# Kernel tuning notes

Hardware: AMD Instinct MI355X
Metric: run time of the kernel (lower is better)

The kernel has to match this reference:

```python
import math
import jax, jax.numpy as jnp
from jax import lax


D_MODEL = 1024
BATCH = 8
SEQ = 2048
DEPTH = 4

N_A_LAYERS = DEPTH // 2
N_B_LAYERS = DEPTH - N_A_LAYERS
POOL_WINDOWS = (2, 4, 8, 16)
N_POOL_GROUPS = len(POOL_WINDOWS)
POOL_GROUP = D_MODEL // N_POOL_GROUPS
HEAD_DIM = 64
N_HEADS = D_MODEL // HEAD_DIM
MOBA_BLOCK = 256
MOBA_TOPK = 3
Q_BLOCK = 128
NUM_BUCKETS = 32
MAX_DISTANCE = 128
D_FF = -(-8 * D_MODEL // (3 * 256)) * 256
EPS = 1e-6


def rmsnorm(x, g):
    xf = x.astype(jnp.float32)
    y = xf * lax.rsqrt(jnp.mean(xf * xf, axis=-1, keepdims=True) + EPS)
    return (y * g.astype(jnp.float32)).astype(x.dtype)


def pool_mixer(h, w, scale):
    B, T, D = h.shape
    hf = h.astype(jnp.float32)
    csum = jnp.concatenate([jnp.zeros((B, 1, D), jnp.float32), jnp.cumsum(hf, axis=1)], axis=1)
    t = jnp.arange(T)
    outs = []
    for g, win in enumerate(POOL_WINDOWS):
        sl = slice(g * POOL_GROUP, (g + 1) * POOL_GROUP)
        start = jnp.maximum(t + 1 - win, 0)
        cnt = (t + 1 - start).astype(jnp.float32)
        window_sum = csum[:, 1:, sl] - jnp.take(csum[:, :, sl], start, axis=1)
        outs.append(window_sum / cnt[None, :, None] - hf[:, :, sl])
    d = jnp.stack(outs, axis=2).astype(h.dtype)
    y = jnp.einsum('btgc,gce->btge', d, w).reshape(B, T, D)
    return y * scale


def swiglu(h, w_gate_up, w_down):
    gu = h @ w_gate_up
    gate, up = jnp.split(gu, 2, axis=-1)
    return (jax.nn.silu(gate) * up) @ w_down


def rel_bucket(n):
    max_exact = NUM_BUCKETS // 2
    nf = jnp.maximum(n, max_exact).astype(jnp.float32)
    large = max_exact + (jnp.log(nf / max_exact) / math.log(MAX_DISTANCE / max_exact)
                         * (NUM_BUCKETS - max_exact)).astype(jnp.int32)
    large = jnp.minimum(large, NUM_BUCKETS - 1)
    return jnp.where(n < max_exact, n, large)


def shared_kv(x, g, w_kv):
    B, T, D = x.shape
    h = rmsnorm(x, g)
    kv = h @ w_kv
    k, v = jnp.split(kv, 2, axis=-1)
    n_blocks = -(-T // MOBA_BLOCK)
    pad = n_blocks * MOBA_BLOCK - T

    def to_blocks(a):
        a = a.reshape(B, T, N_HEADS, HEAD_DIM).transpose(0, 2, 1, 3)
        a = jnp.pad(a, ((0, 0), (0, 0), (0, pad), (0, 0)))
        return a.reshape(B, N_HEADS, n_blocks, MOBA_BLOCK, HEAD_DIM)

    k_blocks = to_blocks(k)
    v_blocks = to_blocks(v)
    k_mean = jnp.mean(k_blocks.astype(jnp.float32), axis=3).astype(k_blocks.dtype)
    return k_blocks, v_blocks, k_mean


def moba_attention(q, k_blocks, v_blocks, k_mean, rel_bias):
    B, T = q.shape[0], q.shape[1]
    n_q = T // Q_BLOCK
    n_blocks = k_blocks.shape[2]
    topk = min(MOBA_TOPK, n_blocks)
    scale = HEAD_DIM ** -0.5
    h_idx = jnp.arange(N_HEADS)[:, None, None]
    bias_t = rel_bias.T.astype(jnp.float32)
    q_blocks = q.transpose(0, 2, 1, 3).reshape(B, N_HEADS, n_q, Q_BLOCK, HEAD_DIM)
    q_blocks = q_blocks.transpose(0, 2, 1, 3, 4).reshape(B * n_q, N_HEADS, Q_BLOCK, HEAD_DIM)
    b_idx = jnp.repeat(jnp.arange(B), n_q)
    qb_idx = jnp.tile(jnp.arange(n_q), B)
    j_blk = jnp.arange(MOBA_BLOCK)

    def step(args):
        qblk, b, qb = args
        kb = k_blocks[b]
        vb = v_blocks[b]
        km = k_mean[b]
        qs = qb * Q_BLOCK
        own = qs // MOBA_BLOCK
        qpos = qs + jnp.arange(Q_BLOCK)
        gate = jnp.einsum('hqd,hnd->hqn', qblk, km).astype(jnp.float32)
        gate = jnp.where(jnp.arange(n_blocks)[None, None, :] < own, gate, -jnp.inf)
        _, sel = lax.top_k(gate, topk)
        sel_valid = jnp.arange(topk) < jnp.minimum(own, topk)
        k_sel = kb[h_idx, sel]
        v_sel = vb[h_idx, sel]
        s_sel = jnp.einsum('hqd,hqkjd->hqkj', qblk, k_sel).astype(jnp.float32) * scale
        kpos_sel = sel[..., None] * MOBA_BLOCK + j_blk
        k_own = lax.dynamic_index_in_dim(kb, own, axis=1, keepdims=False)
        v_own = lax.dynamic_index_in_dim(vb, own, axis=1, keepdims=False)
        s_own = jnp.einsum('hqd,hjd->hqj', qblk, k_own).astype(jnp.float32) * scale
        kpos_own = own * MOBA_BLOCK + j_blk
        L_sel = topk * MOBA_BLOCK
        s = jnp.concatenate([s_sel.reshape(N_HEADS, Q_BLOCK, L_sel), s_own], axis=-1)
        kpos = jnp.concatenate([kpos_sel.reshape(N_HEADS, Q_BLOCK, L_sel),
                                jnp.broadcast_to(kpos_own[None, None, :], (N_HEADS, Q_BLOCK, MOBA_BLOCK))], axis=-1)
        valid_sel = jnp.broadcast_to(sel_valid[None, None, :, None], (N_HEADS, Q_BLOCK, topk, MOBA_BLOCK)).reshape(N_HEADS, Q_BLOCK, L_sel)
        valid_own = jnp.broadcast_to(kpos_own[None, None, :] <= qpos[None, :, None], (N_HEADS, Q_BLOCK, MOBA_BLOCK))
        valid = jnp.concatenate([valid_sel, valid_own], axis=-1)
        bucket = rel_bucket(jnp.maximum(qpos[None, :, None] - kpos, 0))
        bias = bias_t[h_idx, bucket]
        s = jnp.where(valid, s + bias, -jnp.inf)
        p = jax.nn.softmax(s, axis=-1).astype(vb.dtype)
        p_sel = p[..., :L_sel].reshape(N_HEADS, Q_BLOCK, topk, MOBA_BLOCK)
        p_own = p[..., L_sel:]
        return (jnp.einsum('hqkj,hqkjd->hqd', p_sel, v_sel)
                + jnp.einsum('hqj,hjd->hqd', p_own, v_own))

    o = lax.map(step, (q_blocks, b_idx, qb_idx))
    o = o.reshape(B, n_q, N_HEADS, Q_BLOCK, HEAD_DIM).transpose(0, 1, 3, 2, 4)
    return o.reshape(B, T, D_MODEL)


def setup_inputs(seed: int = 0) -> dict:
    key = jax.random.key(seed)
    ks = jax.random.split(key, 14)
    f32 = jnp.float32
    nrm = lambda k, shape: jax.random.normal(k, shape, f32)
    x = nrm(ks[0], (BATCH, SEQ, D_MODEL))
    norm_mixer = 1.0 + 0.05 * nrm(ks[1], (DEPTH, D_MODEL))
    norm_ffn = 1.0 + 0.05 * nrm(ks[2], (DEPTH, D_MODEL))
    pool_w = nrm(ks[3], (N_A_LAYERS, N_POOL_GROUPS, POOL_GROUP, POOL_GROUP)) * POOL_GROUP ** -0.5
    pool_scale = 1.0 + 0.05 * nrm(ks[4], (N_A_LAYERS, D_MODEL))
    kv_norm = 1.0 + 0.05 * nrm(ks[5], (D_MODEL,))
    w_kv = nrm(ks[6], (D_MODEL, 2 * D_MODEL)) * D_MODEL ** -0.5
    w_q = nrm(ks[7], (N_B_LAYERS, D_MODEL, D_MODEL)) * D_MODEL ** -0.5
    w_o = nrm(ks[8], (N_B_LAYERS, D_MODEL, D_MODEL)) * D_MODEL ** -0.5
    rel_bias = 0.5 * nrm(ks[9], (NUM_BUCKETS, N_HEADS))
    w_gate_up = nrm(ks[10], (DEPTH, D_MODEL, 2 * D_FF)) * D_MODEL ** -0.5
    w_down = nrm(ks[11], (DEPTH, D_FF, D_MODEL)) * D_FF ** -0.5
    final_norm = 1.0 + 0.05 * nrm(ks[12], (D_MODEL,))
    return {'x': x, 'norm_mixer': norm_mixer, 'norm_ffn': norm_ffn, 'pool_w': pool_w,
            'pool_scale': pool_scale, 'kv_norm': kv_norm, 'w_kv': w_kv, 'w_q': w_q, 'w_o': w_o,
            'rel_bias': rel_bias, 'w_gate_up': w_gate_up, 'w_down': w_down, 'final_norm': final_norm}


def reference(x, norm_mixer, norm_ffn, pool_w, pool_scale, kv_norm, w_kv, w_q, w_o,
              rel_bias, w_gate_up, w_down, final_norm):
    B, T, D = x.shape
    k_blocks = v_blocks = k_mean = None
    for layer in range(DEPTH):
        if layer < N_A_LAYERS:
            x = x + pool_mixer(rmsnorm(x, norm_mixer[layer]), pool_w[layer], pool_scale[layer])
        else:
            j = layer - N_A_LAYERS
            if j == 0:
                k_blocks, v_blocks, k_mean = shared_kv(x, kv_norm, w_kv)
            h = rmsnorm(x, norm_mixer[layer])
            q = (h @ w_q[j]).reshape(B, T, N_HEADS, HEAD_DIM)
            o = moba_attention(q, k_blocks, v_blocks, k_mean, rel_bias)
            x = x + o @ w_o[j]
        x = x + swiglu(rmsnorm(x, norm_ffn[layer]), w_gate_up[layer], w_down[layer])
    return rmsnorm(x, final_norm)
```

## Files before the change

### kernel.hip

```cpp
#include <hip/hip_runtime.h>
#include <cstdio>
#include <cstdint>

#define LAS __attribute__((address_space(3)))
typedef unsigned short bf16_t;
typedef short bf16x8 __attribute__((ext_vector_type(8)));
typedef float f32x4 __attribute__((ext_vector_type(4)));
typedef unsigned u32x4 __attribute__((ext_vector_type(4)));
typedef unsigned u32x2 __attribute__((ext_vector_type(2)));
typedef float f32x2_t __attribute__((ext_vector_type(2)));
typedef __bf16 bf16x2_t __attribute__((ext_vector_type(2)));

constexpr int BATCH = 8, SEQ = 2048, D = 1024, M = BATCH * SEQ, DFF = 2816, NGU = 2 * DFF, NH = 16, HD = 64, NBLK = SEQ / 256;
constexpr float EPS = 1e-6f;
constexpr float QSCALE = 0.125f * 1.4426950408889634f;
constexpr float LOG2E = 1.4426950408889634f;

constexpr size_t MiB = 1u << 20;
constexpr size_t WS_CTL = 0;
constexpr size_t WS_KMP = 1 * MiB;
constexpr size_t WS_SS = 2 * MiB;
constexpr size_t WS_BIAS = 3 * MiB;
constexpr size_t WS_WPOOL = 4 * MiB;
constexpr size_t WS_WKVQ = 5 * MiB;
// ... 99 lines not shown
    const u32x2* xr = (const u32x2*)(XB + (size_t)row * D) + lane; f32x4* orow = (f32x4*)(out + (size_t)row * D) + lane; const f32x4* gr = (const f32x4*)g + lane;
#pragma unroll
    for (int j = 0; j < 4; ++j) { const u32x2 w = xr[64 * j]; const f32x4 gg = gr[64 * j]; const f32x4 v = (f32x4){bf_lo(w.x), bf_hi(w.x), bf_lo(w.y), bf_hi(w.y)}; orow[64 * j] = v * r * gg; }
}

struct Epi {
    const float* base; float* XF; bf16_t* XB; float* SS; bf16_t* ACT; bf16_t* Kb; bf16_t* Vb; bf16_t* Qb; float* KMP;
};
__device__ __forceinline__ float silu_mul(float g, float u) { return g * __builtin_amdgcn_rcpf(1.0f + __builtin_amdgcn_exp2f(g * -LOG2E)) * u; }

namespace pg8 {
#define PG8_LAS __attribute__((address_space(3)))
constexpr int BM = 256, BK = 64, HALF = 128, HTB = HALF * BK * 2  , STAGE_BYTES = 8 * HTB, NXCD = 8, WGM = 8;

#ifndef PG8_OLD_IMAGE
__host__ __device__ __forceinline__ int lds_byte(int r, int c) { return (r >> 3) * 1024 + (r & 7) * 128 + (((c >> 3) ^ ((r >> 1) & 7)) << 4) + (c & 7) * 2; }
__host__ __device__ __forceinline__ void stage_rc(int b, int& R, int& C) { const int st = b >> 10, sb = b & 1023, row = sb >> 7, chs = (sb >> 4) & 7; R = st * 8 + row; C = ((chs ^ ((R >> 1) & 7)) << 3) + ((sb & 15) >> 1); }
#else
__host__ __device__ __forceinline__ int lds_byte(int r, int c) { const int st = (r >> 4) * 2 + (c >> 5), rr = r & 15, cc = c & 31, ob = rr * 64 + cc * 2; return st * 1024 + (ob ^ (((ob >> 9) & 1) << 5)); }
__host__ __device__ __forceinline__ void stage_rc(int b, int& R, int& C) { const int st = b / 1024, sb = b % 1024, swz = sb ^ (((sb >> 9) & 1) << 5); R = (st >> 1) * 16 + swz / 64; C = (st & 1) * 32 + (swz % 64) / 2; }
#endif
__host__ __device__ __forceinline__ int perm32(int rho) { const int n = rho >> 4, i = rho & 15; return 8 * (i >> 2) + 4 * n + (i & 3); }

struct Unit { int pm, pn, hm, ui; };
struct Gemm { const bf16_t* A; const bf16_t* Bt; int lda; int K; int N; int a_pn_cols; };

struct StaticOrder {
    int nM, nN, nwg, G, c;
    __device__ void init(int M_, int N_, int G_, int c_) { nM = M_ / BM; nN = N_ / BM; nwg = nM * nN; G = G_; c = c_; }
    __device__ bool next(int i, Unit& u) const {
        const long L = (long)i * G + c; if (L >= nwg) return false;
        int wgid = (int)L; { const int q = nwg / NXCD, r = nwg % NXCD, xcd = wgid % NXCD, off = wgid / NXCD; wgid = (xcd < r ? xcd * (q + 1) : r * (q + 1) + (xcd - r) * q) + off; }
        const int nig = WGM * nN, gid = wgid / nig, fm = gid * WGM, gsz = (nM - fm) < WGM ? (nM - fm) : WGM;
        u.pm = fm + ((wgid % nig) % gsz); u.pn = (wgid % nig) / gsz; u.hm = -1; u.ui = i; return true;
    }
};
struct TailHalfOrder : StaticOrder {
    __device__ bool next(int i, Unit& u) const {
        const int full = nwg / G;
        if (i < full || 2 * (nwg % G) != G) return StaticOrder::next(i, u);
        if (i > full) return false;
        const int xcd = c % NXCD, k = c / NXCD, off = full * (G / NXCD) + (k >> 1);
        const int q = nwg / NXCD; int wgid = xcd * q + off;
        const int nig = WGM * nN, gid = wgid / nig, fm = gid * WGM, gsz = (nM - fm) < WGM ? (nM - fm) : WGM;
        u.pm = fm + ((wgid % nig) % gsz); u.pn = (wgid % nig) / gsz; u.hm = k & 1; u.ui = i; return true;
    }
};

struct EpiResid {
    static constexpr bool PERM = true; static constexpr bool RSTD_PRE = false;
    const bf16_t* XB; bf16_t* XBo; float* SS;
    float* fout; const float* gfin; float* slots; unsigned* cnt; int tid;
    __device__ __forceinline__ void operator()(const f32x4 (&acc)[2][2][4][2], const Unit& u, int wr, int wc, int fr, int fq) const {
        if (fout) { final_fused(acc, u, wr, wc, fr, fq); return; }
#pragma unroll
        for (int ai = 0; ai < 2; ++ai) rows(acc[ai], u, ai, wr, wc, fr, fq);
    }
    __device__ __forceinline__ void final_fused(const f32x4 (&acc)[2][2][4][2], const Unit& u, int wr, int wc, int fr, int fq) const {
        const int col0 = u.pn * BM + wc * 32 + 8 * fq;
        PG8_LAS float* P = (PG8_LAS float*)(131072 + 8192);
        PG8_LAS float* R = (PG8_LAS float*)(131072 + 8192 + 4096);
#pragma unroll
        for (int ai = 0; ai < 2; ++ai)
#pragma unroll
            for (int m = 0; m < 4; ++m) { const int rl = ai * HALF + wr * 64 + m * 16 + fr; const size_t off = (size_t)(u.pm * BM + rl) * D + col0; float ssq = 0.f;
#pragma unroll
                for (int bj = 0; bj < 2; ++bj) { const u32x4 b = *(const u32x4*)(XB + off + bj * HALF); const f32x4 a0 = acc[ai][bj][m][0], a1 = acc[ai][bj][m][1];
                    const float v0 = bf_lo(b.x) + a0.x, v1 = bf_hi(b.x) + a0.y, v2 = bf_lo(b.y) + a0.z, v3 = bf_hi(b.y) + a0.w, v4 = bf_lo(b.z) + a1.x, v5 = bf_hi(b.z) + a1.y, v6 = bf_lo(b.w) + a1.z, v7 = bf_hi(b.w) + a1.w;
                    ssq += ((v0 * v0 + v1 * v1) + (v2 * v2 + v3 * v3)) + ((v4 * v4 + v5 * v5) + (v6 * v6 + v7 * v7)); }
                ssq = xor32_sum(xor16_sum(ssq));
                if (fq == 0) P[rl * 4 + wc] = ssq; }
        asm volatile("s_waitcnt lgkmcnt(0)" ::: "memory"); __builtin_amdgcn_s_barrier(); asm volatile("" ::: "memory");
        if (tid < 256) { const float s = (P[tid * 4] + P[tid * 4 + 1]) + (P[tid * 4 + 2] + P[tid * 4 + 3]);
// ... 1 lines not shown
        asm volatile("s_waitcnt vmcnt(0)" ::: "memory"); __builtin_amdgcn_s_barrier(); asm volatile("" ::: "memory");
        if (tid == 0) __hip_atomic_fetch_add(cnt + 64 * u.pm, 1u, __ATOMIC_RELAXED, __HIP_MEMORY_SCOPE_AGENT);
        if (tid < 64) { unsigned spins = 0;
            while ((unsigned)__builtin_amdgcn_readfirstlane((int)__hip_atomic_load(cnt + 64 * u.pm, __ATOMIC_RELAXED, __HIP_MEMORY_SCOPE_AGENT)) < 4u) { __builtin_amdgcn_s_sleep(2); if (++spins > (1u << 22)) break; } }
        asm volatile("s_waitcnt vmcnt(0) lgkmcnt(0)" ::: "memory"); __builtin_amdgcn_s_barrier(); asm volatile("" ::: "memory");
        if (tid < 256) { const float* sl = slots + (size_t)(u.pm * BM + tid) * 4; float s = 0.f;
#pragma unroll
            for (int t = 0; t < 4; ++t) s += __hip_atomic_load(sl + t, __ATOMIC_RELAXED, __HIP_MEMORY_SCOPE_AGENT);
            R[tid] = 1.0f / sqrtf(s * (1.0f / D) + EPS); }
        asm volatile("s_waitcnt vmcnt(0) lgkmcnt(0)" ::: "memory"); __builtin_amdgcn_s_barrier(); asm volatile("" ::: "memory");
        f32x4 g4[2][2];
#pragma unroll
        for (int bj = 0; bj < 2; ++bj) { g4[bj][0] = *(const f32x4*)(gfin + col0 + bj * HALF); g4[bj][1] = *(const f32x4*)(gfin + col0 + bj * HALF + 4); }
#pragma unroll
        for (int ai = 0; ai < 2; ++ai)
#pragma unroll
            for (int m = 0; m < 4; ++m) { const int rl = ai * HALF + wr * 64 + m * 16 + fr; const size_t off = (size_t)(u.pm * BM + rl) * D + col0; const float rs = R[rl];
#pragma unroll
                for (int bj = 0; bj < 2; ++bj) { const u32x4 b = *(const u32x4*)(XB + off + bj * HALF); const f32x4 a0 = acc[ai][bj][m][0], a1 = acc[ai][bj][m][1];
                    f32x4 o0, o1; o0.x = (bf_lo(b.x) + a0.x) * rs; o0.y = (bf_hi(b.x) + a0.y) * rs; o0.z = (bf_lo(b.y) + a0.z) * rs; o0.w = (bf_hi(b.y) + a0.w) * rs;
                    o1.x = (bf_lo(b.z) + a1.x) * rs; o1.y = (bf_hi(b.z) + a1.y) * rs; o1.z = (bf_lo(b.w) + a1.z) * rs; o1.w = (bf_hi(b.w) + a1.w) * rs;
                    __builtin_nontemporal_store(o0 * g4[bj][0], (f32x4*)(fout + off + bj * HALF)); __builtin_nontemporal_store(o1 * g4[bj][1], (f32x4*)(fout + off + bj * HALF + 4)); } }
    }
    __device__ __forceinline__ void rows(const f32x4 (&a)[2][4][2], const Unit& u, int ai, int wr, int wc, int fr, int fq) const {
        const int col0 = u.pn * BM + wc * 32 + 8 * fq;
        {
#ifdef EPI_BATCH
            u32x4 xb[4][2];
#pragma unroll
            for (int m = 0; m < 4; ++m)
#pragma unroll
                for (int bj = 0; bj < 2; ++bj) xb[m][bj] = *(const u32x4*)(XB + (size_t)(u.pm * BM + ai * HALF + wr * 64 + m * 16 + fr) * D + col0 + bj * HALF);
            __builtin_amdgcn_sched_barrier(0);
#endif
#pragma unroll
            for (int m = 0; m < 4; ++m) { const int row = u.pm * BM + ai * HALF + wr * 64 + m * 16 + fr; const size_t off = (size_t)row * D + col0; float ssq = 0.f;
#pragma unroll
                for (int bj = 0; bj < 2; ++bj) {
#ifdef EPI_BATCH
                    const u32x4 b = xb[m][bj];
#else
                    const u32x4 b = *(const u32x4*)(XB + off + bj * HALF);
#endif
                    const f32x4 a0 = a[bj][m][0], a1 = a[bj][m][1];
                    u32x4 w; w.x = cvtpk(bf_lo(b.x) + a0.x, bf_hi(b.x) + a0.y); w.y = cvtpk(bf_lo(b.y) + a0.z, bf_hi(b.y) + a0.w);
                    w.z = cvtpk(bf_lo(b.z) + a1.x, bf_hi(b.z) + a1.y); w.w = cvtpk(bf_lo(b.w) + a1.z, bf_hi(b.w) + a1.w);
                    *(u32x4*)(XBo + off + bj * HALF) = w;
                    const float r0 = bf_lo(w.x), r1 = bf_hi(w.x), r2 = bf_lo(w.y), r3 = bf_hi(w.y), r4 = bf_lo(w.z), r5 = bf_hi(w.z), r6 = bf_lo(w.w), r7 = bf_hi(w.w);
                    ssq += ((r0 * r0 + r1 * r1) + (r2 * r2 + r3 * r3)) + ((r4 * r4 + r5 * r5) + (r6 * r6 + r7 * r7)); }
                ssq = xor32_sum(xor16_sum(ssq));
                if (fq == 0) SS[(size_t)row * 16 + u.pn * 4 + wc] = ssq; }
        }
    }
};
constexpr int RSTD_TAB_OFF = 131072 + 4096, RSTD_SLOTS = 6;
struct RstdPre { f32x4 v[RSTD_SLOTS / 2][4]; bool ok[RSTD_SLOTS / 2]; };
template <class Sched> __device__ __forceinline__ void rstd_pre_load(RstdPre& P, const float* SS, const Sched& S, int wid, int tid) {
#pragma unroll
    for (int k = 0; k < RSTD_SLOTS / 2; ++k) { Unit t; P.ok[k] = S.next(2 * k + (wid >> 2), t); const int pm = P.ok[k] ? t.pm : 0;
        const f32x4* p = (const f32x4*)(SS + (size_t)(pm * BM + (tid & 255)) * 16);
#pragma unroll
        for (int q = 0; q < 4; ++q) P.v[k][q] = p[q]; }
}
__device__ __forceinline__ void rstd_pre_store(const RstdPre& P, int wid, int tid) {
    PG8_LAS float* tab = (PG8_LAS float*)(RSTD_TAB_OFF);
#pragma unroll
    for (int k = 0; k < RSTD_SLOTS / 2; ++k) { const f32x4 a = P.v[k][0], b = P.v[k][1], c = P.v[k][2], d = P.v[k][3];
        const float s = (((a.x + a.y) + (a.z + a.w)) + ((b.x + b.y) + (b.z + b.w))) + (((c.x + c.y) + (c.z + c.w)) + ((d.x + d.y) + (d.z + d.w)));
        if (P.ok[k]) tab[(2 * k + (wid >> 2)) * 256 + (tid & 255)] = 1.0f / sqrtf(s * (1.0f / D) + EPS); }
}
struct EpiSwiglu {
    static constexpr bool PERM = true; static constexpr bool RSTD_PRE = true;
    bf16_t* ACT; const float* SS; int tid; int skip;
    __device__ __forceinline__ void operator()(const f32x4 (&acc)[2][2][4][2], const Unit& u, int wr, int wc, int fr, int fq) const {
        if (skip && SS[0] != 123456.75f) return;
        const int col0 = u.pn * HALF + wc * 32 + 8 * fq;
        const PG8_LAS float* tab = (const PG8_LAS float*)(RSTD_TAB_OFF) + u.ui * 256;
        const int nai = u.hm < 0 ? 2 : 1, rb = u.hm < 0 ? 0 : u.hm * HALF;
#pragma unroll
        for (int ai = 0; ai < 2; ++ai) if (ai < nai)
#pragma unroll
            for (int m = 0; m < 4; ++m) { const int rl = rb + ai * HALF + wr * 64 + m * 16 + fr, row = u.pm * BM + rl; const float rs = tab[rl];
                const f32x4 g0 = acc[ai][0][m][0] * rs, g1 = acc[ai][0][m][1] * rs, u0 = acc[ai][1][m][0] * rs, u1 = acc[ai][1][m][1] * rs;
                const f32x4 x0 = g0 * -LOG2E, x1 = g1 * -LOG2E;
                f32x4 e0, e1; e0.x = __builtin_amdgcn_exp2f(x0.x); e0.y = __builtin_amdgcn_exp2f(x0.y); e0.z = __builtin_amdgcn_exp2f(x0.z); e0.w = __builtin_amdgcn_exp2f(x0.w);
                e1.x = __builtin_amdgcn_exp2f(x1.x); e1.y = __builtin_amdgcn_exp2f(x1.y); e1.z = __builtin_amdgcn_exp2f(x1.z); e1.w = __builtin_amdgcn_exp2f(x1.w);
                const f32x4 d0 = e0 + 1.0f, d1 = e1 + 1.0f;
                f32x4 r0, r1; r0.x = __builtin_amdgcn_rcpf(d0.x); r0.y = __builtin_amdgcn_rcpf(d0.y); r0.z = __builtin_amdgcn_rcpf(d0.z); r0.w = __builtin_amdgcn_rcpf(d0.w);
                r1.x = __builtin_amdgcn_rcpf(d1.x); r1.y = __builtin_amdgcn_rcpf(d1.y); r1.z = __builtin_amdgcn_rcpf(d1.z); r1.w = __builtin_amdgcn_rcpf(d1.w);
                const f32x4 o0 = (g0 * u0) * r0, o1 = (g1 * u1) * r1;
                u32x4 w; w.x = cvtpk(o0.x, o0.y); w.y = cvtpk(o0.z, o0.w); w.z = cvtpk(o1.x, o1.y); w.w = cvtpk(o1.z, o1.w);
                st16_wt(ACT + (size_t)row * DFF + col0, w); }
    }
};
struct EpiKVQ {
    static constexpr bool PERM = true; static constexpr bool RSTD_PRE = true;
    bf16_t* Kb; bf16_t* Qb; float* KMP; const float* SS; int pn_off; int tid;
    __device__ __forceinline__ void operator()(const f32x4 (&acc)[2][2][4][2], const Unit& u, int wr, int wc, int fr, int fq) const {
        const int tile = u.pn + pn_off, t = tile >> 2, col0 = (tile & 3) * BM + wc * 32 + 8 * fq;
        const PG8_LAS float* tab = (const PG8_LAS float*)(RSTD_TAB_OFF) + u.ui * 256;
        bf16_t* dst = (t == 2) ? Qb : Kb + (size_t)t * ((size_t)M * D);
#pragma unroll
        for (int ai = 0; ai < 2; ++ai) {
            f32x4 cs[2][2];
#pragma unroll
            for (int bj = 0; bj < 2; ++bj)
#pragma unroll
                for (int n = 0; n < 2; ++n) cs[bj][n] = (f32x4){0.f, 0.f, 0.f, 0.f};
#pragma unroll
            for (int m = 0; m < 4; ++m) { const int rl = ai * HALF + wr * 64 + m * 16 + fr, row = u.pm * BM + rl; const float rs = tab[rl];
#pragma unroll
                for (int bj = 0; bj < 2; ++bj) { const f32x4 v0 = acc[ai][bj][m][0] * rs, v1 = acc[ai][bj][m][1] * rs; cs[bj][0] = cs[bj][0] + v0; cs[bj][1] = cs[bj][1] + v1;
                    u32x4 w; w.x = cvtpk(v0.x, v0.y); w.y = cvtpk(v0.z, v0.w); w.z = cvtpk(v1.x, v1.y); w.w = cvtpk(v1.z, v1.w);
                    *(u32x4*)(dst + (size_t)row * D + col0 + bj * HALF) = w; } }
            if (t == 0) {
#pragma unroll
                for (int bj = 0; bj < 2; ++bj)
#pragma unroll
                    for (int n = 0; n < 2; ++n) { f32x4 c = cs[bj][n];
                        c.x = row16_sum(c.x); c.y = row16_sum(c.y); c.z = row16_sum(c.z); c.w = row16_sum(c.w);
                        if (fr == 0) *(f32x4*)(KMP + ((size_t)u.pm * 4 + 2 * ai + wr) * D + col0 + bj * HALF + 4 * n) = c; }
            }
        }
// ... 8 lines not shown
#pragma unroll
    for (int i = 0; i < 2; ++i) { int R, C; stage_rc(tid * 16 + i * 8192, R, C); const int Rb = Epi::PERM ? ((R & ~31) + perm32(R & 31)) : R;
        voffA[i] = (unsigned)(R * lda + C) * 2u; voffB[i] = (unsigned)(Rb * K + C) * 2u; }
    const size_t kstep = (size_t)(BK * 2);
    const size_t hstepA = (size_t)HALF * lda * 2, hstepB = (size_t)HALF * K * 2;
    const size_t tstepA = 2 * hstepA, tstepB = 2 * hstepB;
    const size_t pnA = (size_t)g.a_pn_cols * 2;
    const unsigned ldsw = (unsigned)wid * 1024u;
    const int aoff[2] = {lds_byte(wr * 64 + fr, fq * 8), lds_byte(wr * 64 + fr, fq * 8 + 32)}, boff[2] = {lds_byte(wc * 32 + fr, fq * 8), lds_byte(wc * 32 + fr, fq * 8 + 32)};
#define PG8_SA(b, h) (((b) * 2 + (h)) * HTB)
#define PG8_SB(b, h) ((4 + (b) * 2 + (h)) * HTB)
#define PG8_STAGE(bufoff, gbase, voff) do { _Pragma("unroll") for (int _i = 0; _i < 2; ++_i) \
        __builtin_amdgcn_global_load_lds((const unsigned*)((const char*)(gbase) + (voff)[_i]), (PG8_LAS unsigned*)(lds + (bufoff) + ldsw + _i * 8192), 16, 0, 0); } while (0)
#define PG8_LDA(dst, b, h) do { _Pragma("unroll") for (int m = 0; m < 4; ++m) _Pragma("unroll") for (int k = 0; k < 2; ++k) dst[m][k] = *(const PG8_LAS bf16x8*)(lds + PG8_SA(b, h) + aoff[k] + m * 2048); } while (0)
#define PG8_LDB(dst, b, h) do { _Pragma("unroll") for (int n = 0; n < 2; ++n) _Pragma("unroll") for (int k = 0; k < 2; ++k) dst[n][k] = *(const PG8_LAS bf16x8*)(lds + PG8_SB(b, h) + boff[k] + n * 2048); } while (0)
#define PG8_MMA(ai, bj, At, Bt) do { __builtin_amdgcn_s_setprio(1); _Pragma("unroll") for (int m = 0; m < 4; ++m) _Pragma("unroll") for (int n = 0; n < 2; ++n) _Pragma("unroll") for (int k = 0; k < 2; ++k) \
        acc[ai][bj][m][n] = __builtin_amdgcn_mfma_f32_16x16x32_bf16(Bt[n][k], At[m][k], acc[ai][bj][m][n], 0, 0, 0); __builtin_amdgcn_s_setprio(0); } while (0)
#define PG8_WAIT_V(n) asm volatile("s_waitcnt vmcnt(" #n ")" ::: "memory")
#define PG8_WAIT_L(n) asm volatile("s_waitcnt lgkmcnt(" #n ")" ::: "memory")
#define PG8_BAR __builtin_amdgcn_s_barrier()
#define PG8_SCHED __builtin_amdgcn_sched_barrier(0)
    Unit cur, nxt; int ui = 0;
    if (!S.next(0, cur)) return;
    RstdPre RP; if constexpr (Epi::RSTD_PRE) { rstd_pre_load(RP, E.SS, S, wid, tid); PG8_SCHED; }
    f32x4 acc[2][2][4][2];
#pragma unroll
    for (int a = 0; a < 2; ++a)
#pragma unroll
        for (int b = 0; b < 2; ++b)
#pragma unroll
            for (int m = 0; m < 4; ++m)
#pragma unroll
                for (int n = 0; n < 2; ++n) acc[a][b][m][n] = (f32x4){0.f, 0.f, 0.f, 0.f};
    bf16x8 At[4][2], B0[2][2], B1[2][2];
    const char* cA = (const char*)g.A + (size_t)cur.pm * tstepA + (size_t)cur.pn * pnA + (cur.hm > 0 ? hstepA : 0); const char* cB = (const char*)g.Bt + (size_t)cur.pn * tstepB;
    size_t chs = cur.hm < 0 ? hstepA : 0;
    PG8_STAGE(PG8_SB(0, 0), cB, voffB); PG8_STAGE(PG8_SB(0, 1), cB + hstepB, voffB); PG8_STAGE(PG8_SA(0, 0), cA, voffA); PG8_STAGE(PG8_SA(0, 1), cA + chs, voffA);
    if (wr == 1) PG8_BAR;
    PG8_WAIT_V(2); PG8_BAR;
    PG8_STAGE(PG8_SB(1, 0), cB + kstep, voffB); PG8_STAGE(PG8_SA(1, 0), cA + kstep, voffA); PG8_STAGE(PG8_SB(1, 1), cB + hstepB + kstep, voffB);
    PG8_WAIT_V(6); PG8_BAR;
    if constexpr (Epi::RSTD_PRE) { rstd_pre_store(RP, wid, tid); PG8_SCHED; }
    for (;;) {
        const bool has_next = S.next(ui + 1, nxt);
        const char* nA = has_next ? (const char*)g.A + (size_t)nxt.pm * tstepA + (size_t)nxt.pn * pnA + (nxt.hm > 0 ? hstepA : 0) : cA; const char* nB = has_next ? (const char*)g.Bt + (size_t)nxt.pn * tstepB : cB;
        const size_t nhs = has_next ? (nxt.hm < 0 ? hstepA : 0) : chs; const bool fullu = cur.hm < 0;
        for (int t = 0; t < nt; t += 2) {
            const bool last = (t == nt - 2);
            const char* a1 = cA + (size_t)(t + 1) * kstep;
            const char* a2 = last ? nA : cA + (size_t)(t + 2) * kstep; const char* b2 = last ? nB : cB + (size_t)(t + 2) * kstep;
            const char* a3 = a2 + kstep; const char* b3 = b2 + kstep;
            PG8_LDB(B0, 0, 0); PG8_LDB(B1, 0, 1); PG8_SCHED; PG8_LDA(At, 0, 0); PG8_STAGE(PG8_SA(1, 1), a1 + chs, voffA);
            PG8_WAIT_V(8); PG8_WAIT_L(0); PG8_BAR; PG8_MMA(0, 0, At, B0); PG8_MMA(0, 1, At, B1); PG8_BAR; PG8_SCHED;
            PG8_LDA(At, 0, 1); PG8_STAGE(PG8_SB(0, 0), b2, voffB); PG8_STAGE(PG8_SB(0, 1), b2 + hstepB, voffB); PG8_STAGE(PG8_SA(0, 0), a2, voffA);
            PG8_WAIT_V(8); PG8_WAIT_L(0); PG8_BAR; if (fullu) { PG8_MMA(1, 0, At, B0); PG8_MMA(1, 1, At, B1); } PG8_BAR; PG8_SCHED;
            PG8_LDB(B0, 1, 0); PG8_LDB(B1, 1, 1); PG8_SCHED; PG8_LDA(At, 1, 0); PG8_STAGE(PG8_SA(0, 1), a2 + (last ? nhs : chs), voffA);
            PG8_WAIT_V(8); PG8_WAIT_L(0); PG8_BAR; PG8_MMA(0, 0, At, B0); PG8_MMA(0, 1, At, B1); PG8_BAR; PG8_SCHED;
            PG8_LDA(At, 1, 1); PG8_STAGE(PG8_SB(1, 0), b3, voffB); PG8_STAGE(PG8_SB(1, 1), b3 + hstepB, voffB); PG8_STAGE(PG8_SA(1, 0), a3, voffA);
            PG8_WAIT_V(8); PG8_WAIT_L(0); PG8_BAR; if (fullu) { PG8_MMA(1, 0, At, B0); PG8_MMA(1, 1, At, B1); } PG8_BAR; PG8_SCHED;
        }
        if (wr == 0) PG8_BAR;
        E(acc, cur, wr, wc, fr, fq);
        if (!has_next) break;
#pragma unroll
        for (int a = 0; a < 2; ++a)
// ... 47 lines not shown
__device__ __forceinline__ void build_d_dispatch(PG8_LAS unsigned char* lds, const bf16_t* X, const float* SS, int pm, int g, int ai, int wid, int lane) {
    if (g == 0) build_d<2>(lds, X, SS, pm, 0, ai, wid, lane); else if (g == 1) build_d<4>(lds, X, SS, pm, 1, ai, wid, lane);
    else if (g == 2) build_d<8>(lds, X, SS, pm, 2, ai, wid, lane); else build_d<16>(lds, X, SS, pm, 3, ai, wid, lane);
}
__device__ __forceinline__ void pool_phase(PG8_LAS unsigned char* lds, const bf16_t* XB, const float* SS, const bf16_t* Wp, const StaticOrder& S, const EpiResid& E, const int tid) {
    const int wid = __builtin_amdgcn_readfirstlane(tid >> 6), lane0 = tid & 63, wr = wid >> 2, wc = wid & 3;
    constexpr int K = 256;
    const unsigned ldsw = (unsigned)wid * 1024u;
    Unit u;
    for (int ui = 0; S.next(ui, u); ++ui) {
        const char* cB = (const char*)Wp + (size_t)u.pn * 256 * K * 2;
        for (int ai = 0; ai < 2; ++ai) {
            int lane = lane0; asm volatile("" : "+v"(lane)); const int fr = lane & 15, fq = lane >> 4, tidl = wid * 64 + lane;
            unsigned voffB[2];
#pragma unroll
            for (int i = 0; i < 2; ++i) { int R, C; stage_rc(tidl * 16 + i * 8192, R, C); const int Rb = (R & ~31) + perm32(R & 31); voffB[i] = (unsigned)(Rb * K + C) * 2u; }
#pragma unroll
            for (int kt = 0; kt < 4; ++kt)
#pragma unroll
                for (int i = 0; i < 2; ++i)
                    __builtin_amdgcn_global_load_lds((const unsigned*)(cB + (size_t)kt * (BK * 2) + voffB[i]), (PG8_LAS unsigned*)(lds + (4 + kt) * HTB + ldsw + i * 8192), 16, 0, 0);
            build_d_dispatch(lds, XB, SS, u.pm, u.pn, ai, wid, lane);
            const int aoff[2] = {lds_byte(wr * 64 + fr, fq * 8), lds_byte(wr * 64 + fr, fq * 8 + 32)}, boff[2] = {lds_byte(wc * 32 + fr, fq * 8), lds_byte(wc * 32 + fr, fq * 8 + 32)};
            f32x4 acc[2][4][2];
#pragma unroll
            for (int bj = 0; bj < 2; ++bj) {
                if (bj == 1) {
#pragma unroll
                    for (int kt = 0; kt < 4; ++kt)
#pragma unroll
                        for (int i = 0; i < 2; ++i)
                            __builtin_amdgcn_global_load_lds((const unsigned*)(cB + (size_t)HALF * K * 2 + (size_t)kt * (BK * 2) + voffB[i]), (PG8_LAS unsigned*)(lds + (4 + kt) * HTB + ldsw + i * 8192), 16, 0, 0);
                }
                asm volatile("s_waitcnt vmcnt(0) lgkmcnt(0)" ::: "memory"); __builtin_amdgcn_s_barrier(); asm volatile("" ::: "memory");
#pragma unroll
                for (int m = 0; m < 4; ++m)
#pragma unroll
                    for (int n = 0; n < 2; ++n) acc[bj][m][n] = (f32x4){0.f, 0.f, 0.f, 0.f};
#pragma unroll
                for (int kt = 0; kt < 4; ++kt) {
                    bf16x8 At[4][2], Bt[2][2];
#pragma unroll
                    for (int n = 0; n < 2; ++n)
#pragma unroll
                        for (int k = 0; k < 2; ++k) Bt[n][k] = *(const PG8_LAS bf16x8*)(lds + (4 + kt) * HTB + boff[k] + n * 2048);
#pragma unroll
                    for (int m = 0; m < 4; ++m)
#pragma unroll
                        for (int k = 0; k < 2; ++k) At[m][k] = *(const PG8_LAS bf16x8*)(lds + kt * HTB + aoff[k] + m * 2048);
#pragma unroll
                    for (int m = 0; m < 4; ++m)
#pragma unroll
                        for (int n = 0; n < 2; ++n)
#pragma unroll
                            for (int k = 0; k < 2; ++k) acc[bj][m][n] = __builtin_amdgcn_mfma_f32_16x16x32_bf16(Bt[n][k], At[m][k], acc[bj][m][n], 0, 0, 0);
                }
                asm volatile("s_waitcnt lgkmcnt(0)" ::: "memory"); __builtin_amdgcn_s_barrier(); asm volatile("" ::: "memory");
            }
            E.rows(acc, u, ai, wr, wc, fr, fq);
        }
    }
}
}
#include <hip/hip_bf16.h>
#include <cmath>
namespace attn_body {
using bf16=__hip_bfloat16;
using bf16x8=__attribute__((ext_vector_type(8)))short;
using s16x4=__attribute__((ext_vector_type(4)))short;
using f32x16=__attribute__((ext_vector_type(16)))float;
using u32x4=__attribute__((ext_vector_type(4)))unsigned;
using f32x4=__attribute__((ext_vector_type(4)))float;
constexpr int NHEAD=16,SEQ=2048,D=64,DM=NHEAD*D;
constexpr int NW=8,QBLK=32,QB=QBLK*NW,KVBLK=64;
__device__ __forceinline__ int crow(int r,int hi){return (r&3)+8*(r>>2)+4*hi;}
#define SBAR() __builtin_amdgcn_sched_barrier(0)
typedef __attribute__((address_space(3))) const float* lds_fptr;
__device__ __forceinline__ void bias_load(f32x16&b0,f32x16&b1,int dl,int hi,lds_fptr bt){
  const lds_fptr pb=bt+(dl-4*hi+69);
  #pragma unroll
  for(int r=0;r<16;++r){ const int c=(r&3)+8*(r>>2); b0[r]=pb[59-c]; b1[r]=pb[27-c]; }
}
// ... 371 lines not shown
            const int t = blockIdx.x * (NWAVES * 64) + tid;
            if (t < NH * 128) { const int h = t >> 7, d = t & 127; biasT[t] = (p.rel_bias[rel_bucket(d) * NH + h] - p.rel_bias[31 * NH + h]) * LOG2E; }
        } else if (kind == K_POOL) { PHASE_TID;
            const int ib = layer;
            const bf16_t* XBi = (const bf16_t*)(ws + (ib ? WS_K : WS_XB)); const float* SSi = (const float*)(ws + (ib ? WS_SS2 : WS_SS));
            pg8::EpiResid E; E.XB = XBi; E.XBo = (bf16_t*)(ws + (ib ? WS_XB : WS_K)); E.SS = (float*)(ws + (ib ? WS_SS : WS_SS2)); E.fout = nullptr; E.gfin = nullptr; E.slots = nullptr; E.cnt = nullptr; E.tid = tid;
            if (rep > 0) { E.XBo = (bf16_t*)(ws + WS_DUMMY); E.SS = (float*)(ws + WS_DUMMY); }
            pg8::StaticOrder S; S.init(M, D, G, (int)blockIdx.x);
            poolf::pool_phase(lds + RING_OFF, XBi, SSi, (const bf16_t*)(ws + WS_WPOOL) + (size_t)layer * 262144, S, E, tid);
        } else if (kind == K_WO || kind == K_DOWN) { PHASE_TID;
            pg8::Gemm g; pg8::EpiResid E; E.XB = XB; E.XBo = XB; E.SS = SS; g.N = D; g.a_pn_cols = 0; E.fout = nullptr; E.gfin = nullptr; E.slots = nullptr; E.cnt = nullptr; E.tid = tid;
            if (kind == K_DOWN && layer == 3 && rep == 0 && !(PROBE_EXTRA > 0 && ph >= 17)) { E.fout = ka->p.out; E.gfin = ka->p.final_norm; E.slots = (float*)(ws + WS_SS2); E.cnt = (unsigned*)(ws + WS_CTL) + CW_FIN; }
            if (kind == K_WO) { g.A = Ob; g.lda = D; g.Bt = (const bf16_t*)(ws + WS_WO) + (size_t)(layer - 2) * D * D; g.K = D; }
            else { g.A = ACT; g.lda = DFF; g.Bt = (const bf16_t*)(ws + WS_WDN) + (size_t)layer * WDN_STRIDE; g.K = DFF; }
            if (rep > 0 || (PROBE_EXTRA > 0 && ph >= 17)) { E.XBo = (bf16_t*)(ws + WS_DUMMY); E.SS = (float*)(ws + WS_DUMMY); }
            pg8::StaticOrder S; S.init(M, g.N, G, (int)blockIdx.x);
            pg8::gemm_phase<pg8::EpiResid, pg8::StaticOrder>(lds + RING_OFF, g, S, E, tid);
        } else if (kind == K_UP) { PHASE_TID;
            pg8::Gemm g; g.A = XB; g.lda = D; g.Bt = (const bf16_t*)(ws + WS_WGU) + (size_t)layer * WGU_STRIDE; g.K = D; g.N = NGU; g.a_pn_cols = 0;
            pg8::EpiSwiglu E; E.ACT = ACT; E.SS = SS; E.tid = tid; E.skip = 0;
#if defined(REP_VARIANT)
            if (rep > 0) { E.skip = 1; E.ACT = (bf16_t*)(ws + WS_DUMMY); }
#endif
            pg8::TailHalfOrder S; S.init(M, g.N, G, (int)blockIdx.x);
            pg8::gemm_phase<pg8::EpiSwiglu, pg8::TailHalfOrder>(lds + RING_OFF, g, S, E, tid);
        } else if (kind == K_QGEMM) { PHASE_TID;
            pg8::Gemm g; g.A = XB; g.lda = D; g.K = D; g.a_pn_cols = 0;
            pg8::EpiKVQ E; E.Kb = Kb; E.Qb = Qb; E.KMP = KMP; E.SS = SS; E.tid = tid;
            if (layer == 2) { g.Bt = (const bf16_t*)(ws + WS_WKVQ); g.N = 3 * D; E.pn_off = 0; } else { g.Bt = (const bf16_t*)(ws + WS_WQ1); g.N = D; E.pn_off = 8; }
            pg8::StaticOrder S; S.init(M, g.N, G, (int)blockIdx.x);
            pg8::gemm_phase<pg8::EpiKVQ, pg8::StaticOrder>(lds + RING_OFF, g, S, E, tid);
        } else if (kind == K_ATTN) { PHASE_TID;
#if NAIVE_ATTN
            const int hw = blockIdx.x * 2 + (tid >> 8), NHW = G * 2;
            for (int w = hw; w < BATCH * NH * 4; w += NHW) { const int bh = w >> 2, s = w & 3;
                attn_naive_unit(Qb, Kb, Vb, KMP, biasT, Ob, bh >> 4, bh & 15, s, tid & 255);
                attn_naive_unit(Qb, Kb, Vb, KMP, biasT, Ob, bh >> 4, bh & 15, 7 - s, tid & 255); }
#else
            const int bx = blockIdx.x, vcu = (G % 8 == 0) ? (bx % 8) * (G / 8) + bx / 8 : bx;
            for (int u2 = 2 * vcu; u2 < BATCH * NH * 8; u2 += (u2 & 1) ? 2 * G - 1 : 1) { const int pp = u2 >> 1, bh = pp >> 2, s = pp & 3, own = (u2 & 1) ? 7 - s : s;
#if defined(REP_VARIANT)
                if (rep > 0) attn_body::attn_unit<8, true>(bh >> 4, bh & 15, own, (const attn_body::bf16*)Qb, (const attn_body::bf16*)Kb, (const attn_body::bf16*)Vb, (attn_body::bf16*)(ws + WS_DUMMY), KMP, biasT, (char*)lds_raw + RING_OFF, wave); else
#endif
                attn_body::attn_unit<8>(bh >> 4, bh & 15, own, (const attn_body::bf16*)Qb, (const attn_body::bf16*)Kb, (const attn_body::bf16*)Vb, (attn_body::bf16*)Ob, KMP, biasT, (char*)lds_raw + RING_OFF, wave); }
#endif
        }
        if (rep + 1 < reps) xcd_barrier(bar, IS_T0);
        }
        if (multi && ph + 1 < hi) { xcd_barrier(bar, IS_T0); if (REP_KIND == 100) xcd_barrier(bar, IS_T0); }
    }
}

extern "C" void kernel_launch(void* const* d_in, const int* in_sizes, int n_in, void* d_out, int out_size, void* d_ws, size_t ws_size, hipStream_t stream) {
    static int grid = 0;
    if (grid == 0) {
        if (n_in != 13 || in_sizes[0] != M * D || out_size != M * D || ws_size < ((REP_KIND >= 0 || PROBE_EXTRA > 0) ? WS_DUMMY + 64 * MiB : WS_END)) {
            fprintf(stderr, "kernel_launch: unexpected shapes (n_in %d, in0 %d, out %d, ws %zu); nothing launched\n", n_in, n_in > 0 ? in_sizes[0] : -1, out_size, ws_size); grid = -1; return; }
        int dev = 0, cus = 0, per_cu = 0;
        if (hipGetDevice(&dev) != hipSuccess || hipDeviceGetAttribute(&cus, hipDeviceAttributeMultiprocessorCount, dev) != hipSuccess) { fprintf(stderr, "kernel_launch: device query failed\n"); grid = -1; return; }
        if (hipFuncSetAttribute((const void*)mk_fwd, hipFuncAttributeMaxDynamicSharedMemorySize, LDS_BYTES) != hipSuccess) { fprintf(stderr, "kernel_launch: hipFuncSetAttribute failed\n"); grid = -1; return; }
        if (hipOccupancyMaxActiveBlocksPerMultiprocessor(&per_cu, (const void*)mk_fwd, NWAVES * 64, LDS_BYTES) != hipSuccess || per_cu < 1) {
            fprintf(stderr, "kernel_launch: occupancy query reports %d workgroups per CU; nothing launched\n", per_cu); (void)hipGetLastError(); grid = -1; return; }
        if (cus < 256) { fprintf(stderr, "kernel_launch: %d CUs; this kernel's unit tables are sized for 256 workgroups; nothing launched\n", cus); grid = -1; return; }
        grid = 256;
    }
    if (grid < 0) return;
    if (hipMemsetAsync((char*)d_ws + WS_CTL, 0, 1 * MiB, stream) != hipSuccess) { fprintf(stderr, "kernel_launch: hipMemsetAsync failed\n"); return; }
    Args a{};
    a.p.x = (const float*)d_in[0]; a.p.norm_mixer = (const float*)d_in[1]; a.p.norm_ffn = (const float*)d_in[2]; a.p.pool_w = (const float*)d_in[3]; a.p.pool_scale = (const float*)d_in[4];
    a.p.kv_norm = (const float*)d_in[5]; a.p.w_kv = (const float*)d_in[6]; a.p.w_q = (const float*)d_in[7]; a.p.w_o = (const float*)d_in[8]; a.p.rel_bias = (const float*)d_in[9];
    a.p.w_gate_up = (const float*)d_in[10]; a.p.w_down = (const float*)d_in[11]; a.p.final_norm = (const float*)d_in[12];
    a.p.out = (float*)d_out; a.p.ws = (unsigned char*)d_ws;
    a.ph_lo = 0; a.ph_hi = N_PHASES;
    hipLaunchKernelGGL(mk_fwd, dim3(grid), dim3(NWAVES * 64), LDS_BYTES, stream, a);
    const hipError_t le = hipPeekAtLastError();
    if (le != hipSuccess) fprintf(stderr, "kernel_launch: launch failed: %s\n", hipGetErrorName(le));
}
```

Baseline: 1.524 ms.

## Replace preloaded rstd slots with tagged LDS table; prefetch residual before GEMM half

Drops the per-unit rstd prefetch, which used fixed slots sized for a 256-workgroup schedule, in favour of an LDS rstd table tagged by row-panel. The table is recomputed only when the panel changes, and the launcher now accepts fewer CUs. In the pool-mixer GEMM, the residual bf16 loads for the epilogue are issued before the second half's MMA with a partial vmcnt wait, so their latency overlaps compute. The cost is an extra barrier whenever a panel changes and more live registers for the prefetched residual. Probe-only macros are also added.

```diff
diff --git a/kernel.hip b/kernel.hip
--- a/kernel.hip
+++ b/kernel.hip
@@ -145,7 +145,7 @@
 #endif
 __host__ __device__ __forceinline__ int perm32(int rho) { const int n = rho >> 4, i = rho & 15; return 8 * (i >> 2) + 4 * n + (i & 3); }
 
-struct Unit { int pm, pn, hm, ui; };
+struct Unit { int pm, pn, hm; };
 struct Gemm { const bf16_t* A; const bf16_t* Bt; int lda; int K; int N; int a_pn_cols; };
 
 struct StaticOrder {
@@ -155,7 +155,7 @@
         const long L = (long)i * G + c; if (L >= nwg) return false;
         int wgid = (int)L; { const int q = nwg / NXCD, r = nwg % NXCD, xcd = wgid % NXCD, off = wgid / NXCD; wgid = (xcd < r ? xcd * (q + 1) : r * (q + 1) + (xcd - r) * q) + off; }
         const int nig = WGM * nN, gid = wgid / nig, fm = gid * WGM, gsz = (nM - fm) < WGM ? (nM - fm) : WGM;
-        u.pm = fm + ((wgid % nig) % gsz); u.pn = (wgid % nig) / gsz; u.hm = -1; u.ui = i; return true;
+        u.pm = fm + ((wgid % nig) % gsz); u.pn = (wgid % nig) / gsz; u.hm = -1; return true;
     }
 };
 struct TailHalfOrder : StaticOrder {
@@ -166,12 +166,12 @@
         const int xcd = c % NXCD, k = c / NXCD, off = full * (G / NXCD) + (k >> 1);
         const int q = nwg / NXCD; int wgid = xcd * q + off;
         const int nig = WGM * nN, gid = wgid / nig, fm = gid * WGM, gsz = (nM - fm) < WGM ? (nM - fm) : WGM;
-        u.pm = fm + ((wgid % nig) % gsz); u.pn = (wgid % nig) / gsz; u.hm = k & 1; u.ui = i; return true;
+        u.pm = fm + ((wgid % nig) % gsz); u.pn = (wgid % nig) / gsz; u.hm = k & 1; return true;
     }
 };
 
 struct EpiResid {
-    static constexpr bool PERM = true; static constexpr bool RSTD_PRE = false;
+    static constexpr bool PERM = true;
     const bf16_t* XB; bf16_t* XBo; float* SS;
     float* fout; const float* gfin; float* slots; unsigned* cnt; int tid;
     __device__ __forceinline__ void operator()(const f32x4 (&acc)[2][2][4][2], const Unit& u, int wr, int wc, int fr, int fq) const {
@@ -219,6 +219,27 @@
                     o1.x = (bf_lo(b.z) + a1.x) * rs; o1.y = (bf_hi(b.z) + a1.y) * rs; o1.z = (bf_lo(b.w) + a1.z) * rs; o1.w = (bf_hi(b.w) + a1.w) * rs;
                     __builtin_nontemporal_store(o0 * g4[bj][0], (f32x4*)(fout + off + bj * HALF)); __builtin_nontemporal_store(o1 * g4[bj][1], (f32x4*)(fout + off + bj * HALF + 4)); } }
     }
+    __device__ __forceinline__ void rows_load(u32x4 (&xb)[4][2], const Unit& u, int ai, int wr, int wc, int fr, int fq) const {
+        const int col0 = u.pn * BM + wc * 32 + 8 * fq;
+#pragma unroll
+        for (int m = 0; m < 4; ++m)
+#pragma unroll
+            for (int bj = 0; bj < 2; ++bj) xb[m][bj] = *(const u32x4*)(XB + (size_t)(u.pm * BM + ai * HALF + wr * 64 + m * 16 + fr) * D + col0 + bj * HALF);
+    }
+    __device__ __forceinline__ void rows_finish(const f32x4 (&a)[2][4][2], const u32x4 (&xb)[4][2], const Unit& u, int ai, int wr, int wc, int fr, int fq) const {
+        const int col0 = u.pn * BM + wc * 32 + 8 * fq;
+#pragma unroll
+        for (int m = 0; m < 4; ++m) { const int row = u.pm * BM + ai * HALF + wr * 64 + m * 16 + fr; const size_t off = (size_t)row * D + col0; float ssq = 0.f;
+#pragma unroll
+            for (int bj = 0; bj < 2; ++bj) { const u32x4 b = xb[m][bj]; const f32x4 a0 = a[bj][m][0], a1 = a[bj][m][1];
+                u32x4 w; w.x = cvtpk(bf_lo(b.x) + a0.x, bf_hi(b.x) + a0.y); w.y = cvtpk(bf_lo(b.y) + a0.z, bf_hi(b.y) + a0.w);
+                w.z = cvtpk(bf_lo(b.z) + a1.x, bf_hi(b.z) + a1.y); w.w = cvtpk(bf_lo(b.w) + a1.z, bf_hi(b.w) + a1.w);
+                *(u32x4*)(XBo + off + bj * HALF) = w;
+                const float r0 = bf_lo(w.x), r1 = bf_hi(w.x), r2 = bf_lo(w.y), r3 = bf_hi(w.y), r4 = bf_lo(w.z), r5 = bf_hi(w.z), r6 = bf_lo(w.w), r7 = bf_hi(w.w);
+                ssq += ((r0 * r0 + r1 * r1) + (r2 * r2 + r3 * r3)) + ((r4 * r4 + r5 * r5) + (r6 * r6 + r7 * r7)); }
+            ssq = xor32_sum(xor16_sum(ssq));
+            if (fq == 0) SS[(size_t)row * 16 + u.pn * 4 + wc] = ssq; }
+    }
     __device__ __forceinline__ void rows(const f32x4 (&a)[2][4][2], const Unit& u, int ai, int wr, int wc, int fr, int fq) const {
         const int col0 = u.pn * BM + wc * 32 + 8 * fq;
         {
@@ -250,29 +271,23 @@
         }
     }
 };
-constexpr int RSTD_TAB_OFF = 131072 + 4096, RSTD_SLOTS = 6;
-struct RstdPre { f32x4 v[RSTD_SLOTS / 2][4]; bool ok[RSTD_SLOTS / 2]; };
-template <class Sched> __device__ __forceinline__ void rstd_pre_load(RstdPre& P, const float* SS, const Sched& S, int wid, int tid) {
-#pragma unroll
-    for (int k = 0; k < RSTD_SLOTS / 2; ++k) { Unit t; P.ok[k] = S.next(2 * k + (wid >> 2), t); const int pm = P.ok[k] ? t.pm : 0;
-        const f32x4* p = (const f32x4*)(SS + (size_t)(pm * BM + (tid & 255)) * 16);
-#pragma unroll
-        for (int q = 0; q < 4; ++q) P.v[k][q] = p[q]; }
-}
-__device__ __forceinline__ void rstd_pre_store(const RstdPre& P, int wid, int tid) {
-    PG8_LAS float* tab = (PG8_LAS float*)(RSTD_TAB_OFF);
-#pragma unroll
-    for (int k = 0; k < RSTD_SLOTS / 2; ++k) { const f32x4 a = P.v[k][0], b = P.v[k][1], c = P.v[k][2], d = P.v[k][3];
-        const float s = (((a.x + a.y) + (a.z + a.w)) + ((b.x + b.y) + (b.z + b.w))) + (((c.x + c.y) + (c.z + c.w)) + ((d.x + d.y) + (d.z + d.w)));
-        if (P.ok[k]) tab[(2 * k + (wid >> 2)) * 256 + (tid & 255)] = 1.0f / sqrtf(s * (1.0f / D) + EPS); }
-}
+constexpr int RSTD_TAB_OFF = 131072 + 4096, RSTD_TAG_OFF = RSTD_TAB_OFF + 1024;
+__device__ __forceinline__ const PG8_LAS float* rstd_table(const float* SS, int pm, int tid) {
+    PG8_LAS float* tab = (PG8_LAS float*)(RSTD_TAB_OFF); volatile PG8_LAS int* tag = (volatile PG8_LAS int*)(RSTD_TAG_OFF);
+    if (*tag == pm) return tab;
+    if (tid < 256) tab[tid] = row_rstd(SS, pm * BM + tid);
+    asm volatile("s_waitcnt lgkmcnt(0)" ::: "memory"); __builtin_amdgcn_s_barrier(); asm volatile("" ::: "memory");
+    if (tid == 0) *tag = pm;
+    return tab;
+}
+__device__ __forceinline__ void rstd_table_reset(int tid) { if (tid == 0) *(volatile PG8_LAS int*)(RSTD_TAG_OFF) = -1; }
 struct EpiSwiglu {
-    static constexpr bool PERM = true; static constexpr bool RSTD_PRE = true;
+    static constexpr bool PERM = true;
     bf16_t* ACT; const float* SS; int tid; int skip;
     __device__ __forceinline__ void operator()(const f32x4 (&acc)[2][2][4][2], const Unit& u, int wr, int wc, int fr, int fq) const {
         if (skip && SS[0] != 123456.75f) return;
         const int col0 = u.pn * HALF + wc * 32 + 8 * fq;
-        const PG8_LAS float* tab = (const PG8_LAS float*)(RSTD_TAB_OFF) + u.ui * 256;
+        const PG8_LAS float* tab = rstd_table(SS, u.pm, tid);
         const int nai = u.hm < 0 ? 2 : 1, rb = u.hm < 0 ? 0 : u.hm * HALF;
 #pragma unroll
         for (int ai = 0; ai < 2; ++ai) if (ai < nai)
@@ -291,11 +306,11 @@
     }
 };
 struct EpiKVQ {
-    static constexpr bool PERM = true; static constexpr bool RSTD_PRE = true;
+    static constexpr bool PERM = true;
     bf16_t* Kb; bf16_t* Qb; float* KMP; const float* SS; int pn_off; int tid;
     __device__ __forceinline__ void operator()(const f32x4 (&acc)[2][2][4][2], const Unit& u, int wr, int wc, int fr, int fq) const {
         const int tile = u.pn + pn_off, t = tile >> 2, col0 = (tile & 3) * BM + wc * 32 + 8 * fq;
-        const PG8_LAS float* tab = (const PG8_LAS float*)(RSTD_TAB_OFF) + u.ui * 256;
+        const PG8_LAS float* tab = rstd_table(SS, u.pm, tid);
         bf16_t* dst = (t == 2) ? Qb : Kb + (size_t)t * ((size_t)M * D);
 #pragma unroll
         for (int ai = 0; ai < 2; ++ai) {
@@ -350,7 +365,6 @@
 #define PG8_SCHED __builtin_amdgcn_sched_barrier(0)
     Unit cur, nxt; int ui = 0;
     if (!S.next(0, cur)) return;
-    RstdPre RP; if constexpr (Epi::RSTD_PRE) { rstd_pre_load(RP, E.SS, S, wid, tid); PG8_SCHED; }
     f32x4 acc[2][2][4][2];
 #pragma unroll
     for (int a = 0; a < 2; ++a)
@@ -368,7 +382,6 @@
     PG8_WAIT_V(2); PG8_BAR;
     PG8_STAGE(PG8_SB(1, 0), cB + kstep, voffB); PG8_STAGE(PG8_SA(1, 0), cA + kstep, voffA); PG8_STAGE(PG8_SB(1, 1), cB + hstepB + kstep, voffB);
     PG8_WAIT_V(6); PG8_BAR;
-    if constexpr (Epi::RSTD_PRE) { rstd_pre_store(RP, wid, tid); PG8_SCHED; }
     for (;;) {
         const bool has_next = S.next(ui + 1, nxt);
         const char* nA = has_next ? (const char*)g.A + (size_t)nxt.pm * tstepA + (size_t)nxt.pn * pnA + (nxt.hm > 0 ? hstepA : 0) : cA; const char* nB = has_next ? (const char*)g.Bt + (size_t)nxt.pn * tstepB : cB;
@@ -462,7 +475,7 @@
                     __builtin_amdgcn_global_load_lds((const unsigned*)(cB + (size_t)kt * (BK * 2) + voffB[i]), (PG8_LAS unsigned*)(lds + (4 + kt) * HTB + ldsw + i * 8192), 16, 0, 0);
             build_d_dispatch(lds, XB, SS, u.pm, u.pn, ai, wid, lane);
             const int aoff[2] = {lds_byte(wr * 64 + fr, fq * 8), lds_byte(wr * 64 + fr, fq * 8 + 32)}, boff[2] = {lds_byte(wc * 32 + fr, fq * 8), lds_byte(wc * 32 + fr, fq * 8 + 32)};
-            f32x4 acc[2][4][2];
+            f32x4 acc[2][4][2]; u32x4 xb[4][2];
 #pragma unroll
             for (int bj = 0; bj < 2; ++bj) {
                 if (bj == 1) {
@@ -471,8 +484,11 @@
 #pragma unroll
                         for (int i = 0; i < 2; ++i)
                             __builtin_amdgcn_global_load_lds((const unsigned*)(cB + (size_t)HALF * K * 2 + (size_t)kt * (BK * 2) + voffB[i]), (PG8_LAS unsigned*)(lds + (4 + kt) * HTB + ldsw + i * 8192), 16, 0, 0);
+                    __builtin_amdgcn_sched_barrier(0); E.rows_load(xb, u, ai, wr, wc, fr, fq); __builtin_amdgcn_sched_barrier(0);
+                    asm volatile("s_waitcnt vmcnt(8) lgkmcnt(0)" ::: "memory"); __builtin_amdgcn_s_barrier(); asm volatile("" ::: "memory");
+                } else {
+                asm volatile("s_waitcnt vmcnt(0) lgkmcnt(0)" ::: "memory"); __builtin_amdgcn_s_barrier(); asm volatile("" ::: "memory");
                 }
-                asm volatile("s_waitcnt vmcnt(0) lgkmcnt(0)" ::: "memory"); __builtin_amdgcn_s_barrier(); asm volatile("" ::: "memory");
 #pragma unroll
                 for (int m = 0; m < 4; ++m)
 #pragma unroll
@@ -497,7 +513,7 @@
                 }
                 asm volatile("s_waitcnt lgkmcnt(0)" ::: "memory"); __builtin_amdgcn_s_barrier(); asm volatile("" ::: "memory");
             }
-            E.rows(acc, u, ai, wr, wc, fr, fq);
+            E.rows_finish(acc, xb, u, ai, wr, wc, fr, fq);
         }
     }
 }
@@ -915,12 +931,17 @@
 #if defined(REP_VARIANT)
             if (rep > 0) { E.skip = 1; E.ACT = (bf16_t*)(ws + WS_DUMMY); }
 #endif
+#if defined(PROBE_SKIP_EPI)
+            if (PROBE_EXTRA > 0 && ph >= 17) { E.skip = 1; E.ACT = (bf16_t*)(ws + WS_DUMMY); }
+#endif
+            pg8::rstd_table_reset(tid);
             pg8::TailHalfOrder S; S.init(M, g.N, G, (int)blockIdx.x);
             pg8::gemm_phase<pg8::EpiSwiglu, pg8::TailHalfOrder>(lds + RING_OFF, g, S, E, tid);
         } else if (kind == K_QGEMM) { PHASE_TID;
             pg8::Gemm g; g.A = XB; g.lda = D; g.K = D; g.a_pn_cols = 0;
             pg8::EpiKVQ E; E.Kb = Kb; E.Qb = Qb; E.KMP = KMP; E.SS = SS; E.tid = tid;
             if (layer == 2) { g.Bt = (const bf16_t*)(ws + WS_WKVQ); g.N = 3 * D; E.pn_off = 0; } else { g.Bt = (const bf16_t*)(ws + WS_WQ1); g.N = D; E.pn_off = 8; }
+            pg8::rstd_table_reset(tid);
             pg8::StaticOrder S; S.init(M, g.N, G, (int)blockIdx.x);
             pg8::gemm_phase<pg8::EpiKVQ, pg8::StaticOrder>(lds + RING_OFF, g, S, E, tid);
         } else if (kind == K_ATTN) { PHASE_TID;
@@ -932,6 +953,12 @@
 #else
             const int bx = blockIdx.x, vcu = (G % 8 == 0) ? (bx % 8) * (G / 8) + bx / 8 : bx;
             for (int u2 = 2 * vcu; u2 < BATCH * NH * 8; u2 += (u2 & 1) ? 2 * G - 1 : 1) { const int pp = u2 >> 1, bh = pp >> 2, s = pp & 3, own = (u2 & 1) ? 7 - s : s;
+#if defined(PROBE_ATTN_OWN0)
+                if (PROBE_EXTRA > 0 && ph >= 17) attn_body::attn_unit<8>(bh >> 4, bh & 15, PROBE_ATTN_OWN0, (const attn_body::bf16*)Qb, (const attn_body::bf16*)Kb, (const attn_body::bf16*)Vb, (attn_body::bf16*)(ws + WS_DUMMY), KMP, biasT, (char*)lds_raw + RING_OFF, wave); else
+#endif
+#if defined(PROBE_ATTN_NOFIX)
+                if (PROBE_EXTRA > 0 && ph >= 17) attn_body::attn_unit<8, true>(bh >> 4, bh & 15, own, (const attn_body::bf16*)Qb, (const attn_body::bf16*)Kb, (const attn_body::bf16*)Vb, (attn_body::bf16*)(ws + WS_DUMMY), KMP, biasT, (char*)lds_raw + RING_OFF, wave); else
+#endif
 #if defined(REP_VARIANT)
                 if (rep > 0) attn_body::attn_unit<8, true>(bh >> 4, bh & 15, own, (const attn_body::bf16*)Qb, (const attn_body::bf16*)Kb, (const attn_body::bf16*)Vb, (attn_body::bf16*)(ws + WS_DUMMY), KMP, biasT, (char*)lds_raw + RING_OFF, wave); else
 #endif
@@ -954,8 +981,8 @@
         if (hipFuncSetAttribute((const void*)mk_fwd, hipFuncAttributeMaxDynamicSharedMemorySize, LDS_BYTES) != hipSuccess) { fprintf(stderr, "kernel_launch: hipFuncSetAttribute failed\n"); grid = -1; return; }
         if (hipOccupancyMaxActiveBlocksPerMultiprocessor(&per_cu, (const void*)mk_fwd, NWAVES * 64, LDS_BYTES) != hipSuccess || per_cu < 1) {
             fprintf(stderr, "kernel_launch: occupancy query reports %d workgroups per CU; nothing launched\n", per_cu); (void)hipGetLastError(); grid = -1; return; }
-        if (cus < 256) { fprintf(stderr, "kernel_launch: %d CUs; this kernel's unit tables are sized for 256 workgroups; nothing launched\n", cus); grid = -1; return; }
-        grid = 256;
+        grid = cus;
+        if (grid > 256) grid = 256;
     }
     if (grid < 0) return;
     if (hipMemsetAsync((char*)d_ws + WS_CTL, 0, 1 * MiB, stream) != hipSuccess) { fprintf(stderr, "kernel_launch: hipMemsetAsync failed\n"); return; }
```

After: 1.502 ms (median of 2 runs). About the same (-1.4%).
